# Kernel tuning notes

Measured on AMD Instinct MI355X. Metric: run time of the kernel, lower is better.

## Reference

```python
"""Two layers of a bidirectional hybrid encoder trunk.

Each layer:
  h   = RMSNorm_pre(x)
  p   = h @ W_in   (single combined projection; columns split among the gated-DeltaNet group,
                    the windowed-GQA group and the two branch gates)
  A   = bidirectional chunked gated DeltaNet (centred short conv on q/k/v, L2-normed q/k,
        per-head decay, forward + backward scans with separate decay/beta params, summed,
        gated per-head RMSNorm) -> projected to D_MODEL
  B   = windowed GQA (|t-s| <= 128, banded 128-query blocks) with ALiBi and per-head sink
        logit -> projected to D_MODEL
  x   = x + RMSNorm_post((sigmoid(g_A)*A + sigmoid(g_B)*B) @ W_out)
  x   = x + RMSNorm_post2(relu(RMSNorm_pre2(x) @ W1)^2 @ W2)
Input x: (BATCH, SEQ, D_MODEL) float32. Output: (BATCH, SEQ, D_MODEL).
"""
import math
import jax, jax.numpy as jnp
from jax import lax

D_MODEL = 1024
BATCH = 8
SEQ = 4096
DEPTH = 2

DN_HEADS = 8
DN_DK = 64
DN_DV = 64
DN_CONV = 5
DN_CHUNK = 64
ATTN_HEADS = 8
ATTN_KV_HEADS = 2
ATTN_GROUP = ATTN_HEADS // ATTN_KV_HEADS
ATTN_HD = 64
WINDOW = 128
ATTN_BLOCK = 128
ATTN_SPAN = ATTN_BLOCK + 2 * WINDOW
D_FF = 4 * D_MODEL
NORM_EPS = 1e-6

DN_QK = DN_HEADS * DN_DK
DN_V = DN_HEADS * DN_DV
DN_CONV_CH = 2 * DN_QK + DN_V
ATTN_Q = ATTN_HEADS * ATTN_HD
ATTN_KV = ATTN_KV_HEADS * ATTN_HD
IN_SPLITS = (DN_QK, DN_QK, DN_V, DN_V, 4 * DN_HEADS, ATTN_Q, ATTN_KV, ATTN_KV, 2 * D_MODEL)
IN_COLS = 2 * DN_QK + 2 * DN_V + 4 * DN_HEADS + ATTN_Q + 2 * ATTN_KV + 2 * D_MODEL


def rmsnorm(t, w):
    tf = t.astype(jnp.float32)
    y = tf * lax.rsqrt(jnp.mean(tf * tf, axis=-1, keepdims=True) + NORM_EPS)
    return (y * w.astype(jnp.float32)).astype(t.dtype)


def l2norm(t):
    tf = t.astype(jnp.float32)
    return tf * lax.rsqrt(jnp.sum(tf * tf, axis=-1, keepdims=True) + NORM_EPS)


def split_cols(h, sizes):
    out, o = [], 0
    for s in sizes:
        out.append(h[..., o:o + s])
        o += s
    return out


def short_conv(u, w):
    k = w.shape[0]
    return lax.conv_general_dilated(
        u, w[:, None, :].astype(u.dtype), window_strides=(1,),
        padding=[(k // 2, k // 2)], dimension_numbers=("NWC", "WIO", "NWC"),
        feature_group_count=u.shape[-1])


def chunk_gated_delta(q, k, v, g, beta):
    """Gated delta rule S_t = a_t (I - b_t k_t k_t^T) S_{t-1} + b_t k_t v_t^T, o_t = S_t^T q_t.
    q,k: (B,S,H,dk) unit-norm; v: (B,S,H,dv); g: (B,S,H) log-decay <= 0; beta: (B,S,H).
    Returns (B,S,H,dv) float32."""
    b_, s_, h_, dk = q.shape
    dv = v.shape[-1]
    n = s_ // DN_CHUNK
    f32 = jnp.float32

    def chunks(t):
        return jnp.moveaxis(t.astype(f32).reshape((b_, n, DN_CHUNK) + t.shape[2:]), 2, 3)

    q = chunks(q) * (dk ** -0.5)
    k = chunks(k)
    v = chunks(v)
    g = chunks(g)
    beta = chunks(beta)
    gc = jnp.cumsum(g, axis=-1)
    idx = jnp.arange(DN_CHUNK)
    incl = idx[:, None] >= idx[None, :]
    strict = idx[:, None] > idx[None, :]
    diff = gc[..., :, None] - gc[..., None, :]
    decay = jnp.exp(jnp.where(incl, diff, -jnp.inf))
    kb = k * beta[..., None]
    lmat = jnp.where(strict, jnp.einsum("bnhik,bnhjk->bnhij", kb, k) * decay, 0.0)
    rhs = jnp.concatenate([v * beta[..., None], kb * jnp.exp(gc)[..., None]], axis=-1)
    sol = lax.linalg.triangular_solve(lmat, rhs, left_side=True, lower=True, unit_diagonal=True)
    u = sol[..., :dv]
    w = sol[..., dv:]
    attn = jnp.einsum("bnhik,bnhjk->bnhij", q, k) * decay

    def step(state, inp):
        q_i, k_i, u_i, w_i, gc_i, a_i = inp
        v_new = u_i - jnp.einsum("bhck,bhkv->bhcv", w_i, state)
        o_i = (jnp.einsum("bhck,bhkv->bhcv", q_i * jnp.exp(gc_i)[..., None], state)
               + jnp.einsum("bhij,bhjv->bhiv", a_i, v_new))
        g_last = gc_i[..., -1]
        state = (state * jnp.exp(g_last)[..., None, None]
                 + jnp.einsum("bhck,bhcv->bhkv",
                              k_i * jnp.exp(g_last[..., None] - gc_i)[..., None], v_new))
        return state, o_i

    xs = tuple(jnp.moveaxis(t, 1, 0) for t in (q, k, u, w, gc, attn))
    state0 = jnp.zeros((b_, h_, dk, dv), f32)
    _, o = lax.scan(step, state0, xs)
    o = jnp.moveaxis(jnp.moveaxis(o, 0, 1), 2, 3)
    return o.reshape(b_, s_, h_, dv)


def window_attention(q, k, v, sink):
    """Bidirectional banded GQA, |t-s| <= WINDOW, ALiBi penalty, per-head sink logit.
    q: (B,S,Hq,hd), k,v: (B,S,Hkv,hd), sink: (Hq,). Returns (B,S,Hq*hd)."""
    b_, s_, _, hd = q.shape
    nb = s_ // ATTN_BLOCK
    qb = q.reshape(b_, nb, ATTN_BLOCK, ATTN_KV_HEADS, ATTN_GROUP, hd)
    pad = ((0, 0), (WINDOW, WINDOW), (0, 0), (0, 0))
    kp = jnp.pad(k, pad)
    vp = jnp.pad(v, pad)
    kidx = (jnp.arange(nb) * ATTN_BLOCK)[:, None] + jnp.arange(ATTN_SPAN)[None, :]
    kb = kp[:, kidx]
    vb = vp[:, kidx]
    scores = jnp.einsum("bnqhgd,bnkhd->bnhgqk", qb, kb).astype(jnp.float32) * (hd ** -0.5)
    tpos = (jnp.arange(nb) * ATTN_BLOCK)[:, None] + jnp.arange(ATTN_BLOCK)[None, :]
    spos = kidx - WINDOW
    dist = jnp.abs(tpos[:, :, None] - spos[:, None, :])
    valid = (dist <= WINDOW) & (spos[:, None, :] >= 0) & (spos[:, None, :] < s_)
    slopes = jnp.exp2(-8.0 * jnp.arange(1, ATTN_HEADS + 1, dtype=jnp.float32) / ATTN_HEADS)
    slopes = slopes.reshape(ATTN_KV_HEADS, ATTN_GROUP, 1, 1)
    bias = -slopes * dist[:, None, None].astype(jnp.float32)
    scores = jnp.where(valid[:, None, None], scores + bias, -jnp.inf)
    sink_l = jnp.broadcast_to(
        sink.astype(jnp.float32).reshape(ATTN_KV_HEADS, ATTN_GROUP, 1, 1),
        scores.shape[:-1] + (1,))
    probs = jax.nn.softmax(jnp.concatenate([scores, sink_l], axis=-1), axis=-1)[..., :-1]
    out = jnp.einsum("bnhgqk,bnkhd->bnqhgd", probs.astype(v.dtype), vb)
    return out.reshape(b_, s_, ATTN_HEADS * hd)


def setup_inputs(seed: int = 0) -> dict:
    key = jax.random.key(seed)
    ks = jax.random.split(key, 20)
    f = jnp.float32

    def nrm(k, shape, scale):
        return jax.random.normal(k, shape, f) * scale

    x = nrm(ks[0], (BATCH, SEQ, D_MODEL), 1.0)
    w_in = nrm(ks[1], (DEPTH, D_MODEL, IN_COLS), D_MODEL ** -0.5)
    conv_w = nrm(ks[2], (DEPTH, DN_CONV, DN_CONV_CH), DN_CONV ** -0.5)
    a_log = jnp.log(jax.random.uniform(ks[3], (DEPTH, 2, DN_HEADS), f, 0.5, 4.0))
    dt = jnp.exp(jax.random.uniform(ks[4], (DEPTH, 2, DN_HEADS), f,
                                    math.log(1e-3), math.log(1e-1)))
    dt_bias = dt + jnp.log(-jnp.expm1(-dt))
    dn_norm_w = 1.0 + nrm(ks[5], (DEPTH, DN_DV), 0.01)
    attn_sink = nrm(ks[6], (DEPTH, ATTN_HEADS), 0.5)
    w_up_a = nrm(ks[7], (DEPTH, DN_V, D_MODEL), DN_V ** -0.5)
    w_up_b = nrm(ks[8], (DEPTH, ATTN_Q, D_MODEL), ATTN_Q ** -0.5)
    w_out = nrm(ks[9], (DEPTH, D_MODEL, D_MODEL), D_MODEL ** -0.5)
    norm_mix_pre = 1.0 + nrm(ks[10], (DEPTH, D_MODEL), 0.01)
    norm_mix_post = 1.0 + nrm(ks[11], (DEPTH, D_MODEL), 0.01)
    norm_mlp_pre = 1.0 + nrm(ks[12], (DEPTH, D_MODEL), 0.01)
    norm_mlp_post = 1.0 + nrm(ks[13], (DEPTH, D_MODEL), 0.01)
    w_mlp_in = nrm(ks[14], (DEPTH, D_MODEL, D_FF), D_MODEL ** -0.5)
    w_mlp_out = nrm(ks[15], (DEPTH, D_FF, D_MODEL), D_FF ** -0.5)
    return {"x": x, "w_in": w_in, "conv_w": conv_w, "a_log": a_log, "dt_bias": dt_bias,
            "dn_norm_w": dn_norm_w, "attn_sink": attn_sink, "w_up_a": w_up_a,
            "w_up_b": w_up_b, "w_out": w_out, "norm_mix_pre": norm_mix_pre,
            "norm_mix_post": norm_mix_post, "norm_mlp_pre": norm_mlp_pre,
            "norm_mlp_post": norm_mlp_post, "w_mlp_in": w_mlp_in, "w_mlp_out": w_mlp_out}


def reference(x, w_in, conv_w, a_log, dt_bias, dn_norm_w, attn_sink, w_up_a, w_up_b, w_out,
              norm_mix_pre, norm_mix_post, norm_mlp_pre, norm_mlp_post, w_mlp_in, w_mlp_out):
    b_, s_, _ = x.shape
    flip = lambda t: jnp.flip(t, axis=1)
    for l in range(DEPTH):
        h = rmsnorm(x, norm_mix_pre[l])
        p = h @ w_in[l]
        dq, dk_, dv_, dz, dgates, aq, ak, av, bgates = split_cols(p, IN_SPLITS)

        qkv = jax.nn.silu(short_conv(jnp.concatenate([dq, dk_, dv_], axis=-1), conv_w[l]))
        dq, dk_, dv_ = split_cols(qkv, (DN_QK, DN_QK, DN_V))
        dq = l2norm(dq.reshape(b_, s_, DN_HEADS, DN_DK))
        dk_ = l2norm(dk_.reshape(b_, s_, DN_HEADS, DN_DK))
        dv_ = dv_.reshape(b_, s_, DN_HEADS, DN_DV).astype(jnp.float32)
        a_f, a_b, be_f, be_b = split_cols(dgates.astype(jnp.float32), (DN_HEADS,) * 4)
        decay_rate = jnp.exp(a_log[l].astype(jnp.float32))
        dtb = dt_bias[l].astype(jnp.float32)
        g_f = -decay_rate[0] * jax.nn.softplus(a_f + dtb[0])
        g_b = -decay_rate[1] * jax.nn.softplus(a_b + dtb[1])
        o_fwd = chunk_gated_delta(dq, dk_, dv_, g_f, jax.nn.sigmoid(be_f))
        o_bwd = flip(chunk_gated_delta(flip(dq), flip(dk_), flip(dv_), flip(g_b),
                                       flip(jax.nn.sigmoid(be_b))))
        o_a = (o_fwd + o_bwd).astype(x.dtype)
        o_a = rmsnorm(o_a, dn_norm_w[l]) * jax.nn.silu(dz.reshape(b_, s_, DN_HEADS, DN_DV))
        y_a = o_a.reshape(b_, s_, DN_V) @ w_up_a[l]

        o_b = window_attention(aq.reshape(b_, s_, ATTN_HEADS, ATTN_HD),
                               ak.reshape(b_, s_, ATTN_KV_HEADS, ATTN_HD),
                               av.reshape(b_, s_, ATTN_KV_HEADS, ATTN_HD), attn_sink[l])
        y_b = o_b @ w_up_b[l]

        g_ma, g_mb = split_cols(bgates, (D_MODEL, D_MODEL))
        mix = (jax.nn.sigmoid(g_ma) * y_a + jax.nn.sigmoid(g_mb) * y_b) @ w_out[l]
        x = x + rmsnorm(mix, norm_mix_post[l])

        h = rmsnorm(x, norm_mlp_pre[l])
        u = jnp.square(jax.nn.relu(h @ w_mlp_in[l]))
        x = x + rmsnorm(u @ w_mlp_out[l], norm_mlp_post[l])
    return x
```

## Files before the change

kernel.hip:

```cpp
#include <hip/hip_runtime.h>
#include <hip/hip_cooperative_groups.h>
#include <cstdio>
namespace cg = cooperative_groups;

#define DI __device__ __forceinline__
#define LAS __attribute__((address_space(3)))
typedef unsigned short bf16_t;
typedef unsigned char uchar;
typedef short bf16x8 __attribute__((ext_vector_type(8)));
typedef short bf16x4 __attribute__((ext_vector_type(4)));
typedef float f32x2 __attribute__((ext_vector_type(2)));
typedef float f32x4 __attribute__((ext_vector_type(4)));
typedef float f32x16 __attribute__((ext_vector_type(16)));
typedef unsigned u32x2 __attribute__((ext_vector_type(2)));
typedef unsigned u32x4 __attribute__((ext_vector_type(4)));
typedef __bf16 nbf2 __attribute__((ext_vector_type(2)));

constexpr int MTOK = 32768, DM = 1024, SEQ = 4096;
constexpr float EPS = 1e-6f;
constexpr size_t MiB = 1ull << 20;
constexpr size_t OFF_W = 0, W_LAYER = 30 * MiB;
constexpr size_t WO_IN = 0, WO_UP = 10 * MiB, WO_OUT = 12 * MiB, WO_W1 = 14 * MiB, WO_W2 = 22 * MiB;
constexpr size_t OFF_H = 60 * MiB;
constexpr size_t RB = 124 * MiB;
// ... 92 lines not shown
  if (wr == 1) PG8_BAR;
  PG8_WAIT_V(4); PG8_BAR;
  PG8_STAGE(PG8_SB(1, 0), cB + kstep, voffB); PG8_STAGE(PG8_SA(1, 0), cA + kstep, voffA); PG8_STAGE(PG8_SB(1, 1), cB + hstep + kstep, voffB);
  PG8_WAIT_V(6); PG8_BAR;
  for (;;) {
    const bool has_next = S.next(ui + 1, nxt);
    const char* nA = has_next ? nxt.a : cA; const char* nB = has_next ? nxt.b : cB;
    for (int t = 0; t < nt; t += 2) {
      const bool last = (t == nt - 2);
      const char* a1 = cA + (size_t)(t + 1) * kstep;
      const char* a2 = last ? nA : cA + (size_t)(t + 2) * kstep; const char* b2 = last ? nB : cB + (size_t)(t + 2) * kstep;
      const char* a3 = a2 + kstep; const char* b3 = b2 + kstep;
      PG8_LDB(B0, 0, 0); PG8_SCHED; PG8_LDA(At, 0, 0); PG8_STAGE(PG8_SA(1, 1), a1 + hstep, voffA);
      PG8_WAIT_L(8); PG8_BAR; PG8_WAIT_L(0); PG8_MMA(0, 0, At, B0); PG8_BAR; PG8_SCHED;
      PG8_LDB(B1, 0, 1); PG8_STAGE(PG8_SB(0, 0), b2, voffB);
      PG8_BAR; PG8_WAIT_L(0); PG8_MMA(0, 1, At, B1); PG8_BAR;
      PG8_LDA(At, 0, 1); PG8_STAGE(PG8_SA(0, 0), a2, voffA);
      PG8_BAR; PG8_WAIT_L(0); PG8_MMA(1, 0, At, B0); PG8_BAR; PG8_SCHED;
      PG8_STAGE(PG8_SB(0, 1), b2 + hstep, voffB);
      PG8_WAIT_V(6); PG8_BAR; PG8_MMA(1, 1, At, B1); PG8_BAR;
      PG8_LDB(B0, 1, 0); PG8_SCHED; PG8_LDA(At, 1, 0); PG8_STAGE(PG8_SA(0, 1), a2 + hstep, voffA);
      PG8_WAIT_L(8); PG8_BAR; PG8_WAIT_L(0); PG8_MMA(0, 0, At, B0); PG8_BAR; PG8_SCHED;
      PG8_LDB(B1, 1, 1); PG8_STAGE(PG8_SB(1, 0), b3, voffB);
      PG8_BAR; PG8_WAIT_L(0); PG8_MMA(0, 1, At, B1); PG8_BAR;
      PG8_LDA(At, 1, 1); PG8_STAGE(PG8_SA(1, 0), a3, voffA);
      PG8_BAR; PG8_WAIT_L(0); PG8_MMA(1, 0, At, B0); PG8_BAR; PG8_SCHED;
      PG8_STAGE(PG8_SB(1, 1), b3 + hstep, voffB);
      PG8_WAIT_V(6); PG8_BAR; PG8_MMA(1, 1, At, B1); PG8_BAR;
    }
    E(acc, cur, wr, wc, fr, fq);
    if (!has_next) break;
#pragma unroll
    for (int a = 0; a < 2; ++a)
#pragma unroll
      for (int b = 0; b < 2; ++b)
#pragma unroll
        for (int m = 0; m < 4; ++m)
#pragma unroll
          for (int n = 0; n < 2; ++n) acc[a][b][m][n] = (f32x4){0.f, 0.f, 0.f, 0.f};
    cur = nxt; cA = nA; cB = nB; ++ui;
  }
  PG8_WAIT_V(0);
  if (wr == 0) PG8_BAR;
  PG8_BAR;
#undef PG8_SA
#undef PG8_SB
#undef PG8_STAGE
#undef PG8_LDA
#undef PG8_LDB
#undef PG8_MMA
#undef PG8_WAIT_V
#undef PG8_WAIT_L
#undef PG8_BAR
#undef PG8_SCHED
}

struct EpiF32 {
  static constexpr bool PERM = false;
  float* C; int ldc;
  DI void operator()(const f32x4 (&acc)[2][2][4][2], const Unit& u, int wr, int wc, int fr, int fq) const {
    const int row0 = u.pm * BM + wr * 64 + fr, col0 = u.pn * BM + wc * 32 + 4 * fq;
#pragma unroll
    for (int ai = 0; ai < 2; ++ai)
#pragma unroll
      for (int m = 0; m < 4; ++m) { float* rowp = C + (size_t)(row0 + ai * HALF + m * 16) * ldc + col0;
#pragma unroll
        for (int bj = 0; bj < 2; ++bj)
#pragma unroll
          for (int n = 0; n < 2; ++n) *(f32x4*)(rowp + bj * HALF + n * 16) = acc[ai][bj][m][n]; }
  }
};
template <int ACT> struct EpiBf16 {
  static constexpr bool PERM = true;
  bf16_t* O; int ldc;
  DI void operator()(const f32x4 (&acc)[2][2][4][2], const Unit& u, int wr, int wc, int fr, int fq) const {
    const int row0 = u.pm * BM + wr * 64 + fr, col0 = u.pn * BM + wc * 32 + 8 * fq;
#pragma unroll
    for (int ai = 0; ai < 2; ++ai)
#pragma unroll
      for (int m = 0; m < 4; ++m) { bf16_t* rowp = O + (size_t)(row0 + ai * HALF + m * 16) * ldc + col0;
#pragma unroll
        for (int bj = 0; bj < 2; ++bj) { f32x4 v0 = acc[ai][bj][m][0], v1 = acc[ai][bj][m][1];
          if (ACT == 1) {
#pragma unroll
            for (int j = 0; j < 4; ++j) { float a = fmaxf(v0[j], 0.f), b = fmaxf(v1[j], 0.f); v0[j] = a * a; v1[j] = b * b; } }
          u32x4 w = {pk2(v0[0], v0[1]), pk2(v0[2], v0[3]), pk2(v1[0], v1[1]), pk2(v1[2], v1[3])};
          *(u32x4*)(rowp + bj * HALF) = w; } }
  }
};
struct EpiG1a {
  static constexpr bool PERM = true;
  bf16_t *A, *Z, *C; float* E;
  DI void operator()(const f32x4 (&acc)[2][2][4][2], const Unit& u, int wr, int wc, int fr, int fq) const {
    const int row0 = u.pm * BM + wr * 64 + fr; const int pn = u.pn;
    if (pn == 11) {
      if (wc == 0) {
#pragma unroll
        for (int ai = 0; ai < 2; ++ai)
#pragma unroll
          for (int m = 0; m < 4; ++m)
#pragma unroll
            for (int n = 0; n < 2; ++n) *(f32x4*)(E + (size_t)(row0 + ai * HALF + m * 16) * 32 + 8 * fq + 4 * n) = acc[ai][0][m][n];
      }
      return;
    }
    bf16_t* base; int ld, colt;
    if (pn < 6) { base = A; ld = 1536; colt = pn * 256; } else if (pn < 8) { base = Z; ld = 512; colt = (pn - 6) * 256; } else { base = C; ld = 768; colt = (pn - 8) * 256; }
    const int col0 = colt + wc * 32 + 8 * fq;
#pragma unroll
    for (int ai = 0; ai < 2; ++ai)
#pragma unroll
      for (int m = 0; m < 4; ++m) { bf16_t* rowp = base + (size_t)(row0 + ai * HALF + m * 16) * ld + col0;
#pragma unroll
        for (int bj = 0; bj < 2; ++bj) { const f32x4 v0 = acc[ai][bj][m][0], v1 = acc[ai][bj][m][1];
          u32x4 w = {pk2(v0[0], v0[1]), pk2(v0[2], v0[3]), pk2(v1[0], v1[1]), pk2(v1[2], v1[3])};
          *(u32x4*)(rowp + bj * HALF) = w; } }
  }
};
struct EpiG2 {
  static constexpr bool PERM = true;
  const bf16_t* D; bf16_t* T; bf16_t* Mo;
  DI void operator()(const f32x4 (&acc)[2][2][4][2], const Unit& u, int wr, int wc, int fr, int fq) const {
    const int row0 = u.pm * BM + wr * 64 + fr, col0 = u.pn * BM + wc * 32 + 8 * fq; const int half = u.aux;
#pragma unroll
    for (int ai = 0; ai < 2; ++ai) {
      u32x4 gw[4][2], tw[4][2];
#pragma unroll
      for (int m = 0; m < 4; ++m)
#pragma unroll
        for (int bj = 0; bj < 2; ++bj) { const size_t row = (size_t)(row0 + ai * HALF + m * 16); const int col = col0 + bj * HALF;
          gw[m][bj] = *(const u32x4*)(D + row * 2048 + half * 1024 + col);
          tw[m][bj] = (u32x4){0u, 0u, 0u, 0u};
          if (half) tw[m][bj] = *(const u32x4*)(T + row * 1024 + col); }
#pragma unroll
      for (int m = 0; m < 4; ++m)
#pragma unroll
        for (int bj = 0; bj < 2; ++bj) { const size_t row = (size_t)(row0 + ai * HALF + m * 16); const int col = col0 + bj * HALF;
          const u32x4 g = gw[m][bj], t = tw[m][bj];
          f32x4 v0 = acc[ai][bj][m][0], v1 = acc[ai][bj][m][1];
#pragma unroll
          for (int j = 0; j < 2; ++j) { v0[2 * j] *= sigmoidf_(__uint_as_float(g[j] << 16)); v0[2 * j + 1] *= sigmoidf_(__uint_as_float(g[j] & 0xffff0000u));
            v1[2 * j] *= sigmoidf_(__uint_as_float(g[2 + j] << 16)); v1[2 * j + 1] *= sigmoidf_(__uint_as_float(g[2 + j] & 0xffff0000u)); }
          v0[0] += __uint_as_float(t[0] << 16); v0[1] += __uint_as_float(t[0] & 0xffff0000u); v0[2] += __uint_as_float(t[1] << 16); v0[3] += __uint_as_float(t[1] & 0xffff0000u);
          v1[0] += __uint_as_float(t[2] << 16); v1[1] += __uint_as_float(t[2] & 0xffff0000u); v1[2] += __uint_as_float(t[3] << 16); v1[3] += __uint_as_float(t[3] & 0xffff0000u);
          const u32x4 w = {pk2(v0[0], v0[1]), pk2(v0[2], v0[3]), pk2(v1[0], v1[1]), pk2(v1[2], v1[3])};
          if (half == 0) *(u32x4*)(T + row * 1024 + col) = w; else *(u32x4*)(Mo + row * 1024 + col) = w; }
    }
  }
};
}

DI void rownorm_phase(const int tid, const float* xi, const bf16_t* xib, const bf16_t* y, const float* wpost, float* xo, bf16_t* xob, const float* wh, bf16_t* h) {
  const int lane = tid & 63, gw = blockIdx.x * 8 + (tid >> 6), nw = gridDim.x * 8;
  for (int row = gw; row < MTOK; row += nw) {
    f32x4 xv[4];
#pragma unroll
    for (int j = 0; j < 4; ++j) {
      if (xib) { const u32x2 xb = *(const u32x2*)(xib + (size_t)row * DM + j * 256 + lane * 4);
        xv[j] = (f32x4){__uint_as_float(xb[0] << 16), __uint_as_float(xb[0] & 0xffff0000u), __uint_as_float(xb[1] << 16), __uint_as_float(xb[1] & 0xffff0000u)}; }
      else xv[j] = *(const f32x4*)(xi + (size_t)row * DM + j * 256 + lane * 4);
    }
    if (y) {
      f32x4 yv[4]; float ss = 0.f;
#pragma unroll
      for (int j = 0; j < 4; ++j) { const u32x2 yb = *(const u32x2*)(y + (size_t)row * DM + j * 256 + lane * 4);
        yv[j] = (f32x4){__uint_as_float(yb[0] << 16), __uint_as_float(yb[0] & 0xffff0000u), __uint_as_float(yb[1] << 16), __uint_as_float(yb[1] & 0xffff0000u)}; ss += yv[j][0] * yv[j][0] + yv[j][1] * yv[j][1] + yv[j][2] * yv[j][2] + yv[j][3] * yv[j][3]; }
      const float r = rsqrtf(wsum(ss) * (1.0f / DM) + EPS);
#pragma unroll
      for (int j = 0; j < 4; ++j) { const f32x4 w = *(const f32x4*)(wpost + j * 256 + lane * 4); xv[j] += yv[j] * r * w;
        if (xob) { u32x2 o = {pk2(xv[j][0], xv[j][1]), pk2(xv[j][2], xv[j][3])}; *(u32x2*)(xob + (size_t)row * DM + j * 256 + lane * 4) = o; }
        else *(f32x4*)(xo + (size_t)row * DM + j * 256 + lane * 4) = xv[j]; }
    }
    if (wh) {
      float ss = 0.f;
#pragma unroll
      for (int j = 0; j < 4; ++j) ss += xv[j][0] * xv[j][0] + xv[j][1] * xv[j][1] + xv[j][2] * xv[j][2] + xv[j][3] * xv[j][3];
      const float r = rsqrtf(wsum(ss) * (1.0f / DM) + EPS);
#pragma unroll
      for (int j = 0; j < 4; ++j) { const f32x4 w = *(const f32x4*)(wh + j * 256 + lane * 4); const f32x4 v = xv[j] * r * w;
        u32x2 o = {pk2(v[0], v[1]), pk2(v[2], v[3])}; *(u32x2*)(h + (size_t)row * DM + j * 256 + lane * 4) = o; }
    }
  }
}

DI void wconv_phase(const int tid, const Params& p, LAS uchar* lds, const int t_begin, const int t_end, const int cidx, const int cnum) {
  LAS float* tile = (LAS float*)lds;
  constexpr int T_IN = 160 * 16, T_UP = 64 * 8, T_OUT = 32 * 16, T_W1 = 128 * 16, T_W2 = 32 * 64, T_L = T_IN + T_UP + T_OUT + T_W1 + T_W2;
  for (int t = t_begin + cidx; t < t_end; t += cnum) {
    const int l = t / T_L; int r = t % T_L;
    const float* src; int ldn, K, nsrc0, k0, r0; bf16_t* dst;
    uchar* wl = p.ws + OFF_W + (size_t)l * W_LAYER;
    if (r < T_IN) { const int rt = r / 16, kt = r % 16; r0 = rt * 32; k0 = kt * 64; K = 1024; ldn = 4896; src = p.w_in + (size_t)l * 1024 * 4896; dst = (bf16_t*)(wl + WO_IN);
      nsrc0 = r0 < 2048 ? r0 : r0 < 2816 ? r0 + 32 : r0 < 2848 ? 2048 + (r0 - 2816) : r0 < 3072 ? -1 : 2848 + (r0 - 3072); }
    else if ((r -= T_IN) < T_UP) { const int rt = r / 8, kt = r % 8; r0 = rt * 32; k0 = kt * 64; K = 512; ldn = 1024; dst = (bf16_t*)(wl + WO_UP);
      if (r0 < 1024) { src = p.w_up_a + (size_t)l * 512 * 1024; nsrc0 = r0; } else { src = p.w_up_b + (size_t)l * 512 * 1024; nsrc0 = r0 - 1024; } }
    else if ((r -= T_UP) < T_OUT) { const int rt = r / 16, kt = r % 16; r0 = rt * 32; k0 = kt * 64; K = 1024; ldn = 1024; src = p.w_out + (size_t)l * 1024 * 1024; dst = (bf16_t*)(wl + WO_OUT); nsrc0 = r0; }
    else if ((r -= T_OUT) < T_W1) { const int rt = r / 16, kt = r % 16; r0 = rt * 32; k0 = kt * 64; K = 1024; ldn = 4096; src = p.w_mlp_in + (size_t)l * 1024 * 4096; dst = (bf16_t*)(wl + WO_W1); nsrc0 = r0; }
    else { r -= T_W1; const int rt = r / 64, kt = r % 64; r0 = rt * 32; k0 = kt * 64; K = 4096; ldn = 1024; src = p.w_mlp_out + (size_t)l * 4096 * 1024; dst = (bf16_t*)(wl + WO_W2); nsrc0 = r0; }
    { const int kk = tid >> 3, n4 = (tid & 7) * 4;
      f32x4 v = {0.f, 0.f, 0.f, 0.f};
      if (nsrc0 >= 0) v = *(const f32x4*)(src + (size_t)(k0 + kk) * ldn + nsrc0 + n4);
#pragma unroll
      for (int e = 0; e < 4; ++e) tile[(n4 + e) * 65 + kk] = v[e]; }
    __syncthreads();
    { const int n = tid >> 4, k4 = (tid & 15) * 4;
      const float a = tile[n * 65 + k4], b = tile[n * 65 + k4 + 1], c = tile[n * 65 + k4 + 2], d = tile[n * 65 + k4 + 3];
      u32x2 o = {pk2(a, b), pk2(c, d)};
      *(u32x2*)(dst + (size_t)(r0 + n) * K + k0 + k4) = o; }
    __syncthreads();
  }
}

constexpr unsigned PL_KV = 0, PL_LB = 36864, PL_SM = 110592, PL_KN = 114688, PL_LSTRIDE = 16400;
template <int JB> DI void tri_inv_cols(const LAS float* Lm, const int cl, float (&X)[64]) {
#pragma unroll
  for (int i = 16 * JB; i < 64; ++i) {
    float r0 = (i - 16 * JB == cl) ? 1.0f : 0.0f, r1 = 0.f;
    const LAS float* Li = Lm;
    if (i >= 16 * JB + 3) asm volatile("" : "+v"(Li), "+v"(X[i - 3]));
#pragma unroll
    for (int j4 = 16 * JB; j4 < i; j4 += 4) { const f32x4 lv = *(const LAS f32x4*)(Li + i * 64 + j4);
      r0 -= lv[0] * X[j4]; r1 -= lv[1] * X[j4 + 1]; r0 -= lv[2] * X[j4 + 2]; r1 -= lv[3] * X[j4 + 3]; }
    X[i] = r0 + r1;
  }
}
#define RELAUNDER() int tid = tid_in; asm volatile("" : "+v"(tid)); const int lane = tid & 63, wid = __builtin_amdgcn_readfirstlane(tid >> 6); (void)lane; (void)wid
DI void tri_inv32(const LAS float* Lb, const int c, float (&X)[32]) {
#pragma unroll
  for (int i = 0; i < 32; ++i) {
    float r0 = (i == c) ? 1.0f : 0.0f, r1 = 0.f;
    const LAS float* Li = Lb;
    if (i >= 3) asm volatile("" : "+v"(Li), "+v"(X[i - 3]));
#pragma unroll
    for (int j4 = 0; j4 < i; j4 += 4) { const f32x4 lv = *(const LAS f32x4*)(Li + i * 64 + j4);
      r0 -= lv[0] * X[j4]; r1 -= lv[1] * X[j4 + 1]; r0 -= lv[2] * X[j4 + 2]; r1 -= lv[3] * X[j4 + 3]; }
    X[i] = r0 + r1;
  }
}
DI void dn_prep_item(const int tid_in, const Params& p, const int l, const int pass, const int item, LAS uchar* lds) {
  const int hp = item & 3, c = (item >> 2) & 63, bl = item >> 8, b = pass * 4 + bl;
  const size_t t0 = (size_t)b * SEQ + c * 64;
  const bf16_t* Ab = (const bf16_t*)(p.ws + OFF_A);
  const float* Eb = (const float*)(p.ws + OFF_E);
  bf16_t* QN = (bf16_t*)(p.ws + OFF_QN); bf16_t* KN = (bf16_t*)(p.ws + OFF_KN);
  bf16_t* WN = (bf16_t*)(p.ws + OFF_WN); bf16_t* KD = (bf16_t*)(p.ws + OFF_KD); bf16_t* UT = (bf16_t*)(p.ws + OFF_UT);
  float* GC = (float*)(p.ws + OFF_GC);
  LAS float* sm = (LAS float*)(lds + PL_SM);
  LAS float* gcs = sm; LAS float* bet = sm + 256; LAS float* sclw = sm + 512;
  { RELAUNDER();
    u32x4 st[7];
#pragma unroll
    for (int it = 0; it < 7; ++it) {
      const int idx = it * 512 + tid, row = idx / 48, pc = idx - row * 48, sel = pc >> 3, g8 = pc & 7, hs = sel / 3, which = sel - hs * 3;
      const int sp = c * 64 + row - 2;
      st[it] = (u32x4){0u, 0u, 0u, 0u};
      if (idx < 68 * 48 && sp >= 0 && sp < SEQ) st[it] = *(const u32x4*)(Ab + ((size_t)b * SEQ + sp) * 1536 + which * 512 + (hp * 2 + hs) * 64 + g8 * 8);
    }
#pragma unroll
    for (int it = 0; it < 7; ++it) { const int idx = it * 512 + tid, row = idx / 48, pc = idx - row * 48; if (idx < 68 * 48) *(LAS u32x4*)(lds + PL_LB + row * 784 + pc * 16) = st[it]; }
  }
  __syncthreads();
  { RELAUNDER();
  if (wid >= 6) {
#pragma unroll 1
    for (int mm = 0; mm < 2; ++mm) {
      const int mat = (wid - 6) * 2 + mm, hs = mat >> 1, dir = mat & 1, i = lane, h = hp * 2 + hs;
      const size_t tok = t0 + (dir ? 63 - i : i);
      const float a = Eb[tok * 32 + dir * 8 + h], be = Eb[tok * 32 + 16 + dir * 8 + h];
      const float xg = a + p.dt_bias[l * 16 + dir * 8 + h];
      const float sp = xg > 20.f ? xg : log1pf(__expf(xg));
      float s = -__expf(p.a_log[l * 16 + dir * 8 + h]) * sp;
#pragma unroll
      for (int o = 1; o < 64; o <<= 1) { const float t = __shfl_up(s, o); if (lane >= o) s += t; }
      const float beta = sigmoidf_(be);
      gcs[mat * 64 + i] = s; bet[mat * 64 + i] = beta; sclw[mat * 64 + i] = beta * __expf(s);
      GC[((((size_t)b * 8 + h) * 2 + dir) * 64 + (dir ? 63 - c : c)) * 64 + i] = s;
    }
  } else {
    const int g8 = tid & 7, r48 = tid >> 3, sel = r48 % 6, tg = r48 / 6, hs = sel / 3, which = sel - hs * 3, h = hp * 2 + hs;
    const int ch0 = which * 512 + h * 64 + g8 * 8;
    f32x4 w0[5], w1[5];
#pragma unroll
    for (int j = 0; j < 5; ++j) { const float* wp = p.conv_w + ((size_t)l * 5 + j) * 1536 + ch0; w0[j] = *(const f32x4*)wp; w1[j] = *(const f32x4*)(wp + 4); }
    u32x4 in[12];
#pragma unroll
    for (int r = 0; r < 12; ++r) in[r] = *(const LAS u32x4*)(lds + PL_LB + (8 * tg + r) * 784 + sel * 128 + g8 * 16);
#pragma unroll
    for (int t = 0; t < 8; ++t) {
      const int tok = 8 * tg + t;
      float acc[8];
#pragma unroll
      for (int e = 0; e < 8; ++e) acc[e] = 0.f;
#pragma unroll
      for (int j = 0; j < 5; ++j) { const u32x4 iv = in[t + j];
        acc[0] += w0[j][0] * __uint_as_float(iv[0] << 16); acc[1] += w0[j][1] * __uint_as_float(iv[0] & 0xffff0000u);
        acc[2] += w0[j][2] * __uint_as_float(iv[1] << 16); acc[3] += w0[j][3] * __uint_as_float(iv[1] & 0xffff0000u);
        acc[4] += w1[j][0] * __uint_as_float(iv[2] << 16); acc[5] += w1[j][1] * __uint_as_float(iv[2] & 0xffff0000u);
        acc[6] += w1[j][2] * __uint_as_float(iv[3] << 16); acc[7] += w1[j][3] * __uint_as_float(iv[3] & 0xffff0000u); }
      float ss = 0.f;
#pragma unroll
      for (int e = 0; e < 8; ++e) { acc[e] = acc[e] * __builtin_amdgcn_rcpf(1.0f + __expf(-acc[e])); ss += acc[e] * acc[e]; }
      if (which < 2) {
        ss += __shfl_xor(ss, 1); ss += __shfl_xor(ss, 2); ss += __shfl_xor(ss, 4);
        const float r = rsqrtf(ss + EPS) * (which == 0 ? 0.125f : 1.0f);
#pragma unroll
        for (int e = 0; e < 8; ++e) acc[e] *= r;
      }
      const u32x4 o = {pk2(acc[0], acc[1]), pk2(acc[2], acc[3]), pk2(acc[4], acc[5]), pk2(acc[6], acc[7])};
      if (which < 2) *(u32x4*)((which == 0 ? QN : KN) + (t0 + tok) * 512 + h * 64 + g8 * 8) = o;
      if (which == 1) *(LAS u32x4*)(lds + PL_KN + hs * 9216 + tok * 144 + g8 * 16) = o;
      if (which >= 1) {
        LAS bf16_t* d = (LAS bf16_t*)(lds + PL_KV + hs * 18432 + (which == 2 ? 9216 : 0)) + (g8 * 8) * 72 + tok;
#pragma unroll
        for (int e = 0; e < 4; ++e) { d[(2 * e) * 72] = (bf16_t)(o[e] & 0xffffu); d[(2 * e + 1) * 72] = (bf16_t)(o[e] >> 16); }
      }
    }
  }
  }
  __syncthreads();
  { RELAUNDER();
    const int hs = wid >> 2, tm = (wid >> 1) & 1, tn = wid & 1, h = hp * 2 + hs, r31 = lane & 31, hh = lane >> 5;
    f32x16 kk;
#pragma unroll
    for (int r = 0; r < 16; ++r) kk[r] = 0.f;
#pragma unroll
    for (int s = 0; s < 4; ++s) {
      const bf16x8 a = *(const LAS bf16x8*)(lds + PL_KN + hs * 9216 + (32 * tm + r31) * 144 + 32 * s + 16 * hh);
      const bf16x8 bb = *(const LAS bf16x8*)(lds + PL_KN + hs * 9216 + (32 * tn + r31) * 144 + 32 * s + 16 * hh);
      kk = MFMA32(a, bb, kk);
    }
    LAS float* Lf = (LAS float*)(lds + PL_LB + (hs * 2) * PL_LSTRIDE); LAS float* Lb = (LAS float*)(lds + PL_LB + (hs * 2 + 1) * PL_LSTRIDE);
    const LAS float* gcf = gcs + hs * 128; const LAS float* gcb = gcf + 64; const LAS float* bf_ = bet + hs * 128; const LAS float* bb_ = bf_ + 64;
    const int col = 32 * tn + r31;
#pragma unroll
    for (int r = 0; r < 16; ++r) {
// ... 458 lines not shown
#pragma unroll
      for (int r = 0; r < 16; ++r) { o0[r] = 0.f; o1[r] = 0.f; }
      const int kt0 = q0 >> 5;
#pragma unroll 1
      for (int kt = kt0; kt < kt0 + 9; ++kt) {
        f32x16 sc;
#pragma unroll
        for (int r = 0; r < 16; ++r) sc[r] = 0.f;
#pragma unroll
        for (int s = 0; s < 4; ++s) { const bf16x8 kf = *(const LAS bf16x8*)(Ks + (32 * kt + col) * 72 + 16 * s + 8 * hh); sc = MFMA32(kf, qf[s], sc); }
        float tmax = -INFINITY;
#pragma unroll
        for (int r = 0; r < 16; ++r) {
          const int kl = 32 * kt + (r & 3) + 8 * (r >> 2) + 4 * hh, sg = t0 - 128 + kl, d = q0 + col + 128 - kl, ad = d < 0 ? -d : d;
          const bool valid = (ad <= 128) && (sg >= 0) && (sg < SEQ);
          sc[r] = valid ? sc[r] * 0.125f - slope * (float)ad : -INFINITY;
          tmax = fmaxf(tmax, sc[r]);
        }
        tmax = fmaxf(tmax, __shfl_xor(tmax, 32));
        const float mn = fmaxf(m_run, tmax), alpha = __expf(m_run - mn);
        float psum = 0.f;
#pragma unroll
        for (int r = 0; r < 16; ++r) { sc[r] = __expf(sc[r] - mn); psum += sc[r]; }
        psum += __shfl_xor(psum, 32);
        l_run = l_run * alpha + psum; m_run = mn;
#pragma unroll
        for (int r = 0; r < 16; ++r) { o0[r] *= alpha; o1[r] *= alpha; }
        bf16x8 pf[2];
#pragma unroll
        for (int s = 0; s < 2; ++s) { u32x4 w = {pk2(sc[8 * s], sc[8 * s + 1]), pk2(sc[8 * s + 2], sc[8 * s + 3]), pk2(sc[8 * s + 4], sc[8 * s + 5]), pk2(sc[8 * s + 6], sc[8 * s + 7])}; pf[s] = __builtin_bit_cast(bf16x8, w); }
#pragma unroll
        for (int s = 0; s < 2; ++s) {
          const LAS bf16_t* v0 = VT + col * 392 + 32 * kt + 16 * s + 4 * hh; const LAS bf16_t* v1 = v0 + 32 * 392;
          o0 = MFMA32(cat4(*(const LAS bf16x4*)v0, *(const LAS bf16x4*)(v0 + 8)), pf[s], o0);
          o1 = MFMA32(cat4(*(const LAS bf16x4*)v1, *(const LAS bf16x4*)(v1 + 8)), pf[s], o1);
        }
      }
      const float inv = 1.0f / l_run;
      bf16_t* dst = OB + tokq * 512 + hq * 64 + 4 * hh;
#pragma unroll
      for (int rg = 0; rg < 4; ++rg) {
        u32x2 a = {pk2(o0[4 * rg] * inv, o0[4 * rg + 1] * inv), pk2(o0[4 * rg + 2] * inv, o0[4 * rg + 3] * inv)};
        u32x2 c2 = {pk2(o1[4 * rg] * inv, o1[4 * rg + 1] * inv), pk2(o1[4 * rg + 2] * inv, o1[4 * rg + 3] * inv)};
        *(u32x2*)(dst + 8 * rg) = a; *(u32x2*)(dst + 32 + 8 * rg) = c2;
      }
    }
  }
  __syncthreads();
}


#define XB_TMO      128
#define XB_XCNT(j)  (256  + 64 * (j))
#define XB_XSUB(j)  (1280 + 64 * (j))
#define XB_XGEN(j)  (2304 + 64 * (j))
#define XB_TOP      3328
#define XB_TOPGEN   3392
#define XCD_BAR_WORDS 3456
#define XB_SPIN_CAP (1u << 18)
DI unsigned xb_ld(unsigned* p)              { return __hip_atomic_load(p, __ATOMIC_RELAXED, __HIP_MEMORY_SCOPE_AGENT); }
DI unsigned xb_add(unsigned* p, unsigned v) { return __hip_atomic_fetch_add(p, v, __ATOMIC_RELAXED, __HIP_MEMORY_SCOPE_AGENT); }
DI unsigned xb_xcc_id() { return (unsigned)__builtin_amdgcn_s_getreg((3 << 11) | 20) & 0xFu; }
#define XB_SPIN(cond, bar) do { unsigned _sp = 0; while (cond) { __builtin_amdgcn_s_sleep(1); \
    if ((++_sp & 255u) == 0u) { if (xb_ld(&(bar)[XB_TMO])) break; if (_sp > XB_SPIN_CAP) { atomicAdd(&(bar)[XB_TMO], 1u); break; } } } } while (0)
struct XcdBarrier { unsigned* bar; unsigned x; volatile LAS unsigned* st; };
DI XcdBarrier xcd_barrier_post(unsigned* bar, volatile LAS unsigned* st) {
  XcdBarrier b; b.bar = bar; b.x = xb_xcc_id(); b.st = st;
  if (threadIdx.x == 0) (void)xb_add(&bar[XB_XCNT(b.x)], 1u);
  return b;
}
DI void xcd_barrier_complete(unsigned* bar, unsigned x, unsigned& nloc, unsigned& nx) {
  const unsigned G = gridDim.x * gridDim.y * gridDim.z;
  unsigned sum, cnt, mine, sp = 0u;
  for (;;) {
    sum = 0u; cnt = 0u; mine = 0u;
#pragma unroll
    for (unsigned j = 0; j < 16; ++j) { const unsigned c = xb_ld(&bar[XB_XCNT(j)]); sum += c; cnt += (c > 0u) ? 1u : 0u; mine = (j == x) ? c : mine; }
    if (sum == G) break;
    __builtin_amdgcn_s_sleep(1);
    if ((++sp & 255u) == 0u) { if (xb_ld(&bar[XB_TMO])) break; if (sp > XB_SPIN_CAP) { atomicAdd(&bar[XB_TMO], 1u); break; } }
  }
  nloc = mine > 0u ? mine : 1u; nx = cnt > 0u ? cnt : 1u;
}
DI void xcd_barrier(const XcdBarrier& b) {
  asm volatile("s_waitcnt vmcnt(0)" ::: "memory");
  __syncthreads();
  if (threadIdx.x == 0) {
    unsigned* bar = b.bar;
    __builtin_amdgcn_s_waitcnt(0);
    unsigned nloc = b.st[0], nx = b.st[1];
    if (nloc == 0u) { xcd_barrier_complete(bar, b.x, nloc, nx); b.st[0] = nloc; b.st[1] = nx; }
    const unsigned old = xb_add(&bar[XB_XSUB(b.x)], 1u);
    const unsigned gen = old / nloc;
    if (old + 1u == (gen + 1u) * nloc) {
      __builtin_amdgcn_fence(__ATOMIC_RELEASE, "agent");
      asm volatile("s_waitcnt vmcnt(0)" ::: "memory");
      const unsigned og = xb_add(&bar[XB_TOP], 1u);
      const unsigned tg = og / nx;
      if (og + 1u == (tg + 1u) * nx) xb_add(&bar[XB_TOPGEN], 1u);
      else XB_SPIN(xb_ld(&bar[XB_TOPGEN]) == tg, bar);
      __builtin_amdgcn_fence(__ATOMIC_ACQUIRE, "agent");
      xb_add(&bar[XB_XGEN(b.x)], 1u);
      asm volatile("s_waitcnt vmcnt(0)" ::: "memory");
    } else {
      XB_SPIN(xb_ld(&bar[XB_XGEN(b.x)]) == gen, bar);
      __builtin_amdgcn_fence(__ATOMIC_ACQUIRE, "agent");
      asm volatile("s_waitcnt vmcnt(0)" ::: "memory");
    }
  }
  __syncthreads();
}

constexpr int PH_PER_LAYER = 14, N_PHASES = 1 + 2 * PH_PER_LAYER;

DI void run_phase(const Params& pin, const int ph, LAS uchar* lds) {
  const int G = gridDim.x, c = blockIdx.x;
  int tid = threadIdx.x; asm volatile("" : "+v"(tid));
  Params p = pin; { size_t off = 0; asm volatile("" : "+s"(off)); p.ws = pin.ws + off; }
  if (ph == 0) {
    rownorm_phase(tid, p.x, nullptr, nullptr, nullptr, nullptr, nullptr, p.n_mix_pre, (bf16_t*)(p.ws + OFF_H));
    wconv_phase(tid, p, lds, 0, 2560, c, G);
    return;
  }
  const int l = (ph - 1) / PH_PER_LAYER, k = (ph - 1) % PH_PER_LAYER;
  uchar* wl = p.ws + OFF_W + (size_t)l * W_LAYER;
  switch (k) {
    case 0: {
      pg8::SchedStd S; S.init(p.ws + OFF_H, wl + WO_IN, MTOK, 3072, 1024, G, c);
      pg8::EpiG1a E{(bf16_t*)(p.ws + OFF_A), (bf16_t*)(p.ws + OFF_Z), (bf16_t*)(p.ws + OFF_C), (float*)(p.ws + OFF_E)};
      pg8::gemm_phase(tid, lds, 1024, S, E);
    } break;
    case 1: case 4: { const int pass = k == 1 ? 0 : 1; for (int it = c; it < 1024; it += G) dn_prep_item(tid, p, l, pass, it, lds); } break;
    case 2: case 5: { const int pass = k == 2 ? 0 : 1;
      if (c < 64) dn_scan_block(tid, p, pass, c, lds);
      else { for (int it = c - 64; it < 256; it += G - 64) attn_item(tid, p, l, pass * 256 + it, lds);
        if (l == 0) { if (pass == 0) wconv_phase(tid, p, lds, 2560, 7680, c - 64, G - 64); else wconv_phase(tid, p, lds, 7680, 15360, c - 64, G - 64); } }
    } break;
    case 3: case 6: { const int pass = k == 3 ? 0 : 1; dn_out_phase(tid, p, l, pass, lds); } break;
    case 7: {
      pg8::SchedStd S; S.init(p.ws + OFF_H, wl + WO_IN + (size_t)3072 * 1024 * 2, MTOK, 2048, 1024, G, c);
      pg8::EpiBf16<0> E{(bf16_t*)(p.ws + OFF_D), 2048};
      pg8::gemm_phase(tid, lds, 1024, S, E);
    } break;
    case 8: {
      pg8::SchedG2 S{(const char*)(p.ws + OFF_OA), (long)OFF_OB - (long)OFF_OA, (const char*)(wl + WO_UP), G, c};
      pg8::EpiG2 E{(const bf16_t*)(p.ws + OFF_D), (bf16_t*)(p.ws + OFF_T), (bf16_t*)(p.ws + OFF_H)};
      pg8::gemm_phase(tid, lds, 512, S, E);
    } break;
    case 9: {
      pg8::SchedStd S; S.init(p.ws + OFF_H, wl + WO_OUT, MTOK, 1024, 1024, G, c);
      pg8::EpiBf16<0> E{(bf16_t*)(p.ws + OFF_MIX), 1024};
      pg8::gemm_phase(tid, lds, 1024, S, E);
    } break;
    case 10: rownorm_phase(tid, l == 0 ? p.x : nullptr, l == 0 ? nullptr : (const bf16_t*)p.out, (const bf16_t*)(p.ws + OFF_MIX), p.n_mix_post + l * DM, nullptr, (bf16_t*)(p.ws + OFF_XB), p.n_mlp_pre + l * DM, (bf16_t*)(p.ws + OFF_H)); break;
    case 11: {
      pg8::SchedStd S; S.init(p.ws + OFF_H, wl + WO_W1, MTOK, 4096, 1024, G, c);
      pg8::EpiBf16<1> E{(bf16_t*)(p.ws + OFF_U), 4096};
      pg8::gemm_phase(tid, lds, 1024, S, E);
    } break;
    case 12: {
      pg8::SchedStd S; S.init(p.ws + OFF_U, wl + WO_W2, MTOK, 1024, 4096, G, c);
      pg8::EpiBf16<0> E{(bf16_t*)(p.ws + OFF_Y), 1024};
      pg8::gemm_phase(tid, lds, 4096, S, E);
    } break;
    case 13: rownorm_phase(tid, nullptr, (const bf16_t*)(p.ws + OFF_XB), (const bf16_t*)(p.ws + OFF_Y), p.n_mlp_post + l * DM, l == 0 ? nullptr : p.out, l == 0 ? (bf16_t*)p.out : nullptr,     l == 0 ? p.n_mix_pre + DM : nullptr, (bf16_t*)(p.ws + OFF_H)); break;
  }
}

__global__ void __launch_bounds__(512) mega(Params p, int ph_lo, int ph_hi) {
  extern __shared__ __attribute__((aligned(16))) uchar lds_raw[];
  LAS uchar* lds = (LAS uchar*)lds_raw;
  cg::grid_group grid = cg::this_grid();
  unsigned* bar = (unsigned*)(p.ws + OFF_BAR);
  volatile LAS unsigned* st = (volatile LAS unsigned*)(lds + LDS_ST_OFF);
  if (threadIdx.x < 2) st[threadIdx.x] = 0u;
  if (blockIdx.x == 0) for (int i = threadIdx.x; i < XCD_BAR_WORDS; i += 512) bar[i] = 0u;
  __syncthreads();
  XcdBarrier xb; xb.bar = bar; xb.x = 0; xb.st = st;
  for (int ph = ph_lo; ph <= ph_hi; ++ph) {
    int reps = 1;
#ifdef DUP_MASK
    if (ph > 0 && ((DUP_MASK >> ((ph - 1) % PH_PER_LAYER)) & 1)) reps = 2;
#endif
    for (int r = 0; r < reps; ++r) { if (r) __syncthreads(); run_phase(p, ph, lds); }
    if (ph < ph_hi) { if (ph == ph_lo) { grid.sync(); xb = xcd_barrier_post(bar, st); } else xcd_barrier(xb); }
  }
}

extern "C" void kernel_launch(void* const* d_in, const int* in_sizes, int n_in, void* d_out, int out_size, void* d_ws, size_t ws_size, hipStream_t stream) {
  static int grid_blocks = 0;
  if (!grid_blocks) {
    int dev = 0, cus = 0, per_cu = 0;
    (void)hipGetDevice(&dev);
    (void)hipDeviceGetAttribute(&cus, hipDeviceAttributeMultiprocessorCount, dev);
    (void)hipFuncSetAttribute((const void*)mega, hipFuncAttributeMaxDynamicSharedMemorySize, (int)kDynLds);
    (void)hipOccupancyMaxActiveBlocksPerMultiprocessor(&per_cu, mega, 512, kDynLds);
    if (per_cu < 1) fprintf(stderr, "occupancy query returned %d\n", per_cu);
    grid_blocks = cus;
    if (ws_size < WS_NEEDED) fprintf(stderr, "workspace too small: %zu\n", ws_size);
  }
  Params p{};
  p.x = (const float*)d_in[0]; p.w_in = (const float*)d_in[1]; p.conv_w = (const float*)d_in[2]; p.a_log = (const float*)d_in[3]; p.dt_bias = (const float*)d_in[4];
  p.dn_norm_w = (const float*)d_in[5]; p.attn_sink = (const float*)d_in[6]; p.w_up_a = (const float*)d_in[7]; p.w_up_b = (const float*)d_in[8]; p.w_out = (const float*)d_in[9];
  p.n_mix_pre = (const float*)d_in[10]; p.n_mix_post = (const float*)d_in[11]; p.n_mlp_pre = (const float*)d_in[12]; p.n_mlp_post = (const float*)d_in[13];
  p.w_mlp_in = (const float*)d_in[14]; p.w_mlp_out = (const float*)d_in[15];
  p.out = (float*)d_out; p.ws = (uchar*)d_ws;
  int lo = 0, hi = N_PHASES - 1;
  void* args[] = {&p, &lo, &hi};
  hipError_t e = hipLaunchCooperativeKernel((void*)mega, dim3(grid_blocks), dim3(512), args, kDynLds, stream);
  if (e != hipSuccess) fprintf(stderr, "cooperative launch failed: %s (grid %d)\n", hipGetErrorString(e), grid_blocks);
}
```

Baseline: 3.328 ms.

## Prefetch next row in rownorm phase, hoist norm weights, keep residual in fp32

The row-norm phase now loads the norm weight vectors once per wave instead of once per row. It also issues the global loads for the next row before processing the current one, so memory latency overlaps with compute. Separately, phase 13 now writes the layer-0 residual to the output as fp32 instead of bf16, and phase 10 reads it back as fp32. This improves accuracy but doubles the bytes moved for that residual, and the prefetch adds register pressure.

```diff
diff --git a/kernel.hip b/kernel.hip
--- a/kernel.hip
+++ b/kernel.hip
@@ -268,22 +268,31 @@
 
 DI void rownorm_phase(const int tid, const float* xi, const bf16_t* xib, const bf16_t* y, const float* wpost, float* xo, bf16_t* xob, const float* wh, bf16_t* h) {
   const int lane = tid & 63, gw = blockIdx.x * 8 + (tid >> 6), nw = gridDim.x * 8;
-  for (int row = gw; row < MTOK; row += nw) {
-    f32x4 xv[4];
+  f32x4 wp[4], whv[4];
+#pragma unroll
+  for (int j = 0; j < 4; ++j) { wp[j] = wpost ? *(const f32x4*)(wpost + j * 256 + lane * 4) : (f32x4){0.f, 0.f, 0.f, 0.f}; whv[j] = wh ? *(const f32x4*)(wh + j * 256 + lane * 4) : (f32x4){0.f, 0.f, 0.f, 0.f}; }
+  f32x4 nxf[4]; u32x2 nxb[4], nyb[4];
+#define RN_ISSUE(row_) do { _Pragma("unroll") for (int j = 0; j < 4; ++j) { const size_t o_ = (size_t)(row_) * DM + j * 256 + lane * 4; \
+      nxf[j] = (f32x4){0.f, 0.f, 0.f, 0.f}; nxb[j] = (u32x2){0u, 0u}; nyb[j] = (u32x2){0u, 0u}; \
+      if (xib) nxb[j] = *(const u32x2*)(xib + o_); else nxf[j] = *(const f32x4*)(xi + o_); \
+      if (y) nyb[j] = *(const u32x2*)(y + o_); } } while (0)
+  int row = gw;
+  if (row < MTOK) RN_ISSUE(row);
+  for (; row < MTOK; row += nw) {
+    f32x4 xv[4], yv[4];
 #pragma unroll
     for (int j = 0; j < 4; ++j) {
-      if (xib) { const u32x2 xb = *(const u32x2*)(xib + (size_t)row * DM + j * 256 + lane * 4);
-        xv[j] = (f32x4){__uint_as_float(xb[0] << 16), __uint_as_float(xb[0] & 0xffff0000u), __uint_as_float(xb[1] << 16), __uint_as_float(xb[1] & 0xffff0000u)}; }
-      else xv[j] = *(const f32x4*)(xi + (size_t)row * DM + j * 256 + lane * 4);
-    }
+      xv[j] = xib ? (f32x4){__uint_as_float(nxb[j][0] << 16), __uint_as_float(nxb[j][0] & 0xffff0000u), __uint_as_float(nxb[j][1] << 16), __uint_as_float(nxb[j][1] & 0xffff0000u)} : nxf[j];
+      yv[j] = (f32x4){__uint_as_float(nyb[j][0] << 16), __uint_as_float(nyb[j][0] & 0xffff0000u), __uint_as_float(nyb[j][1] << 16), __uint_as_float(nyb[j][1] & 0xffff0000u)};
+    }
+    if (row + nw < MTOK) RN_ISSUE(row + nw);
     if (y) {
-      f32x4 yv[4]; float ss = 0.f;
-#pragma unroll
-      for (int j = 0; j < 4; ++j) { const u32x2 yb = *(const u32x2*)(y + (size_t)row * DM + j * 256 + lane * 4);
-        yv[j] = (f32x4){__uint_as_float(yb[0] << 16), __uint_as_float(yb[0] & 0xffff0000u), __uint_as_float(yb[1] << 16), __uint_as_float(yb[1] & 0xffff0000u)}; ss += yv[j][0] * yv[j][0] + yv[j][1] * yv[j][1] + yv[j][2] * yv[j][2] + yv[j][3] * yv[j][3]; }
+      float ss = 0.f;
+#pragma unroll
+      for (int j = 0; j < 4; ++j) ss += yv[j][0] * yv[j][0] + yv[j][1] * yv[j][1] + yv[j][2] * yv[j][2] + yv[j][3] * yv[j][3];
       const float r = rsqrtf(wsum(ss) * (1.0f / DM) + EPS);
 #pragma unroll
-      for (int j = 0; j < 4; ++j) { const f32x4 w = *(const f32x4*)(wpost + j * 256 + lane * 4); xv[j] += yv[j] * r * w;
+      for (int j = 0; j < 4; ++j) { xv[j] += yv[j] * r * wp[j];
         if (xob) { u32x2 o = {pk2(xv[j][0], xv[j][1]), pk2(xv[j][2], xv[j][3])}; *(u32x2*)(xob + (size_t)row * DM + j * 256 + lane * 4) = o; }
         else *(f32x4*)(xo + (size_t)row * DM + j * 256 + lane * 4) = xv[j]; }
     }
@@ -293,10 +302,11 @@
       for (int j = 0; j < 4; ++j) ss += xv[j][0] * xv[j][0] + xv[j][1] * xv[j][1] + xv[j][2] * xv[j][2] + xv[j][3] * xv[j][3];
       const float r = rsqrtf(wsum(ss) * (1.0f / DM) + EPS);
 #pragma unroll
-      for (int j = 0; j < 4; ++j) { const f32x4 w = *(const f32x4*)(wh + j * 256 + lane * 4); const f32x4 v = xv[j] * r * w;
+      for (int j = 0; j < 4; ++j) { const f32x4 v = xv[j] * r * whv[j];
         u32x2 o = {pk2(v[0], v[1]), pk2(v[2], v[3])}; *(u32x2*)(h + (size_t)row * DM + j * 256 + lane * 4) = o; }
     }
   }
+#undef RN_ISSUE
 }
 
 DI void wconv_phase(const int tid, const Params& p, LAS uchar* lds, const int t_begin, const int t_end, const int cidx, const int cnum) {
@@ -1061,7 +1071,7 @@
       pg8::EpiBf16<0> E{(bf16_t*)(p.ws + OFF_MIX), 1024};
       pg8::gemm_phase(tid, lds, 1024, S, E);
     } break;
-    case 10: rownorm_phase(tid, l == 0 ? p.x : nullptr, l == 0 ? nullptr : (const bf16_t*)p.out, (const bf16_t*)(p.ws + OFF_MIX), p.n_mix_post + l * DM, nullptr, (bf16_t*)(p.ws + OFF_XB), p.n_mlp_pre + l * DM, (bf16_t*)(p.ws + OFF_H)); break;
+    case 10: rownorm_phase(tid, l == 0 ? p.x : p.out, nullptr, (const bf16_t*)(p.ws + OFF_MIX), p.n_mix_post + l * DM, nullptr, (bf16_t*)(p.ws + OFF_XB), p.n_mlp_pre + l * DM, (bf16_t*)(p.ws + OFF_H)); break;
     case 11: {
       pg8::SchedStd S; S.init(p.ws + OFF_H, wl + WO_W1, MTOK, 4096, 1024, G, c);
       pg8::EpiBf16<1> E{(bf16_t*)(p.ws + OFF_U), 4096};
@@ -1072,7 +1082,7 @@
       pg8::EpiBf16<0> E{(bf16_t*)(p.ws + OFF_Y), 1024};
       pg8::gemm_phase(tid, lds, 4096, S, E);
     } break;
-    case 13: rownorm_phase(tid, nullptr, (const bf16_t*)(p.ws + OFF_XB), (const bf16_t*)(p.ws + OFF_Y), p.n_mlp_post + l * DM, l == 0 ? nullptr : p.out, l == 0 ? (bf16_t*)p.out : nullptr,     l == 0 ? p.n_mix_pre + DM : nullptr, (bf16_t*)(p.ws + OFF_H)); break;
+    case 13: rownorm_phase(tid, nullptr, (const bf16_t*)(p.ws + OFF_XB), (const bf16_t*)(p.ws + OFF_Y), p.n_mlp_post + l * DM, p.out, nullptr, l == 0 ? p.n_mix_pre + DM : nullptr, (bf16_t*)(p.ws + OFF_H)); break;
   }
 }
 
```

New measurement: 3.220 ms. 3.3% less time.
